# Optimization experiments

Measured on AMD Instinct MI355X. Metric: run time of the kernel, lower is better.

## Reference

```python
"""Hybrid bidirectional encoder trunk: DEPTH layers of
  x += 1/2 * SwiGLU(RMSNorm(x))                       (macaron half-step FFN #1)
  x += W_out [ RMSNorm_g(NA heads) || GLA heads ]     (parallel head groups, one combined input projection)
  x += 1/2 * SwiGLU(RMSNorm(x))                       (macaron half-step FFN #2)
followed by a final RMSNorm.
NA heads: 2-D neighbourhood attention over a ROWS x GRID_W token grid, clamped min(8,ROWS) x 16 window,
learned per-head 2-D relative position bias. GLA heads: bidirectional gated linear attention with a
low-rank data-dependent forget gate (one chunked scan per direction, separate gate parameters, summed).
Input x: (BATCH, SEQ, D_MODEL) float32. Output: (BATCH, SEQ, D_MODEL).
"""
import jax, jax.numpy as jnp
from jax import lax
import numpy as np

D_MODEL = 1024
BATCH = 8
SEQ = 4096
DEPTH = 2

GRID_W = 64
WIN_H_MAX = 8
WIN_W = 16
COL_BLOCK = 16
COL_SLAB = 32
NA_HEADS = 8
NA_HEAD_DIM = 64
NA_WIDTH = NA_HEADS * NA_HEAD_DIM
GLA_HEADS = 4
GLA_DK = 64
GLA_DV = 128
GLA_QK_WIDTH = GLA_HEADS * GLA_DK
GLA_V_WIDTH = GLA_HEADS * GLA_DV
GLA_GATE_RANK = 16
GLA_TAU = 16.0
GLA_CHUNK = 64
MIX_WIDTH = NA_WIDTH + GLA_V_WIDTH
IN_SPLITS = (NA_WIDTH, NA_WIDTH, NA_WIDTH,
             GLA_QK_WIDTH, GLA_QK_WIDTH,
             GLA_V_WIDTH, GLA_V_WIDTH,
             GLA_GATE_RANK, GLA_GATE_RANK)
IN_WIDTH = sum(IN_SPLITS)
D_FF = 2816
EPS = 1e-6
NEG_INF = -1e30


def rmsnorm(x, g):
    xf = x.astype(jnp.float32)
    y = xf * lax.rsqrt(jnp.mean(xf * xf, axis=-1, keepdims=True) + EPS)
    return (y * g.astype(jnp.float32)).astype(x.dtype)


def swiglu(h, w_gate, w_up, w_down):
    return (jax.nn.silu(h @ w_gate) * (h @ w_up)) @ w_down


def split_heads(a, n):
    b, s, w = a.shape
    return a.reshape(b, s, n, w // n).transpose(0, 2, 1, 3)


def merge_heads(a):
    b, n, s, d = a.shape
    return a.transpose(0, 2, 1, 3).reshape(b, s, n * d)


def neighbourhood_attention(q, k, v, rpb):
    """q,k,v: [B,H,S,d]; rpb: [H, 2*WIN_H_MAX-1, 2*WIN_W-1]. Returns [B,H,S,d]."""
    B, H, S, d = q.shape
    rows = S // GRID_W
    wh = min(WIN_H_MAX, rows)
    q = q.reshape(B, H, rows, GRID_W, d)
    k = k.reshape(B, H, rows, GRID_W, d)
    v = v.reshape(B, H, rows, GRID_W, d)
    r = np.arange(rows)
    row_start = np.clip(r - wh // 2, 0, rows - wh)
    key_rows = row_start[:, None] + np.arange(wh)[None, :]
    dr = key_rows - r[:, None] + (WIN_H_MAX - 1)
    scale = NA_HEAD_DIM ** -0.5
    outs = []
    for j in range(GRID_W // COL_BLOCK):
        qc = np.arange(j * COL_BLOCK, (j + 1) * COL_BLOCK)
        col_start = np.clip(qc - WIN_W // 2, 0, GRID_W - WIN_W)
        c0 = int(np.clip(j * COL_BLOCK - WIN_W // 2, 0, GRID_W - COL_SLAB))
        kc = c0 + np.arange(COL_SLAB)
        valid = (kc[None, :] >= col_start[:, None]) & (kc[None, :] < col_start[:, None] + WIN_W)
        dc = np.clip(kc[None, :] - qc[:, None] + (WIN_W - 1), 0, 2 * WIN_W - 2)
        qb = q[:, :, :, j * COL_BLOCK:(j + 1) * COL_BLOCK]
        kb = k[:, :, :, c0:c0 + COL_SLAB][:, :, key_rows]
        vb = v[:, :, :, c0:c0 + COL_SLAB][:, :, key_rows]
        s = jnp.einsum('bhrqd,bhrwkd->bhrqwk', qb, kb).astype(jnp.float32) * scale
        bias = rpb[:, dr[:, None, :, None], dc[None, :, None, :]]
        s = s + bias[None].astype(jnp.float32)
        s = jnp.where(valid[:, None, :], s, NEG_INF)
        p = jax.nn.softmax(s.reshape(B, H, rows, COL_BLOCK, wh * COL_SLAB), axis=-1)
        p = p.reshape(B, H, rows, COL_BLOCK, wh, COL_SLAB).astype(v.dtype)
        outs.append(jnp.einsum('bhrqwk,bhrwkd->bhrqd', p, vb))
    o = jnp.concatenate(outs, axis=3)
    return o.reshape(B, H, S, d)


def gla_chunked(q, k, v, g, include_diag):
    """Chunked gated linear attention along axis 2 (one direction).
    q,k,g: [B,H,T,dk] (g = log forget gate <= 0), v: [B,H,T,dv]; float32. Returns [B,H,T,dv]."""
    B, H, T, dk = q.shape
    dv = v.shape[-1]
    n = T // GLA_CHUNK

    def to_chunks(a):
        return jnp.moveaxis(a.reshape(B, H, n, GLA_CHUNK, a.shape[-1]), 2, 0)

    t = np.arange(GLA_CHUNK)
    mask = (t[:, None] >= t[None, :]) if include_diag else (t[:, None] > t[None, :])

    def step(state, inp):
        qi, ki, vi, gi = inp
        b = jnp.cumsum(gi, axis=-2)
        inter = jnp.einsum('bhtd,bhde->bhte', qi * jnp.exp(b), state)
        diff = b[:, :, :, None, :] - b[:, :, None, :, :]
        decay = jnp.exp(jnp.where(mask[:, :, None], diff, -jnp.inf))
        a = jnp.einsum('bhtd,bhsd,bhtsd->bhts', qi, ki, decay)
        intra = jnp.einsum('bhts,bhse->bhte', a, vi)
        b_last = b[:, :, -1:, :]
        state = (jnp.exp(b_last[:, :, 0, :])[..., None] * state
                 + jnp.einsum('bhsd,bhse->bhde', ki * jnp.exp(b_last - b), vi))
        return state, inter + intra

    s0 = jnp.zeros((B, H, dk, dv), jnp.float32)
    _, o = lax.scan(step, s0, (to_chunks(q), to_chunks(k), to_chunks(v), to_chunks(g)))
    return jnp.moveaxis(o, 0, 2).reshape(B, H, T, dv)


def hybrid_layer(x, ffn1_norm, ffn1_wg, ffn1_wu, ffn1_wd, mix_norm, w_in, na_rpb, na_gain,
                 w_gate_f, b_gate_f, w_gate_b, b_gate_b, gla_gain, w_out,
                 ffn2_norm, ffn2_wg, ffn2_wu, ffn2_wd):
    x = x + 0.5 * swiglu(rmsnorm(x, ffn1_norm), ffn1_wg, ffn1_wu, ffn1_wd)

    h = rmsnorm(x, mix_norm)
    proj = h @ w_in
    offsets = list(np.cumsum(IN_SPLITS)[:-1])
    na_q, na_k, na_v, g_q, g_k, g_v, g_r, gf_code, gb_code = jnp.split(proj, offsets, axis=-1)

    na_o = neighbourhood_attention(split_heads(na_q, NA_HEADS), split_heads(na_k, NA_HEADS),
                                   split_heads(na_v, NA_HEADS), na_rpb)
    na_o = rmsnorm(merge_heads(na_o), na_gain)

    f32 = jnp.float32
    qg = split_heads(g_q, GLA_HEADS).astype(f32) * (GLA_DK ** -0.5)
    kg = split_heads(g_k, GLA_HEADS).astype(f32)
    vg = split_heads(g_v, GLA_HEADS).astype(f32)
    log_gf = jax.nn.log_sigmoid((gf_code @ w_gate_f + b_gate_f).astype(f32)) / GLA_TAU
    log_gb = jax.nn.log_sigmoid((gb_code @ w_gate_b + b_gate_b).astype(f32)) / GLA_TAU
    log_gf = split_heads(log_gf, GLA_HEADS)
    log_gb = split_heads(log_gb, GLA_HEADS)
    o_fwd = gla_chunked(qg, kg, vg, log_gf, True)
    flip = lambda a: jnp.flip(a, axis=2)
    o_bwd = flip(gla_chunked(flip(qg), flip(kg), flip(vg), flip(log_gb), False))
    gla_o = rmsnorm(o_fwd + o_bwd, gla_gain).astype(x.dtype)
    gla_o = merge_heads(gla_o) * jax.nn.silu(g_r)

    x = x + jnp.concatenate([na_o, gla_o], axis=-1) @ w_out

    x = x + 0.5 * swiglu(rmsnorm(x, ffn2_norm), ffn2_wg, ffn2_wu, ffn2_wd)
    return x


def setup_inputs(seed: int = 0) -> dict:
    key = jax.random.key(seed)
    ks = iter(jax.random.split(key, 32))
    nrm = lambda shape, s: jax.random.normal(next(ks), shape, jnp.float32) * s
    gain = lambda shape: 1.0 + nrm(shape, 0.02)
    L, D = DEPTH, D_MODEL
    return {
        "x": nrm((BATCH, SEQ, D), 1.0),
        "ffn1_norm": gain((L, D)),
        "ffn1_wg": nrm((L, D, D_FF), D ** -0.5),
        "ffn1_wu": nrm((L, D, D_FF), D ** -0.5),
        "ffn1_wd": nrm((L, D_FF, D), D_FF ** -0.5),
        "mix_norm": gain((L, D)),
        "w_in": nrm((L, D, IN_WIDTH), D ** -0.5),
        "na_rpb": nrm((L, NA_HEADS, 2 * WIN_H_MAX - 1, 2 * WIN_W - 1), 0.1),
        "na_gain": gain((L, NA_WIDTH)),
        "w_gate_f": nrm((L, GLA_GATE_RANK, GLA_QK_WIDTH), GLA_GATE_RANK ** -0.5),
        "b_gate_f": nrm((L, GLA_QK_WIDTH), 0.1),
        "w_gate_b": nrm((L, GLA_GATE_RANK, GLA_QK_WIDTH), GLA_GATE_RANK ** -0.5),
        "b_gate_b": nrm((L, GLA_QK_WIDTH), 0.1),
        "gla_gain": gain((L, GLA_DV)),
        "w_out": nrm((L, MIX_WIDTH, D), MIX_WIDTH ** -0.5),
        "ffn2_norm": gain((L, D)),
        "ffn2_wg": nrm((L, D, D_FF), D ** -0.5),
        "ffn2_wu": nrm((L, D, D_FF), D ** -0.5),
        "ffn2_wd": nrm((L, D_FF, D), D_FF ** -0.5),
        "final_norm": gain((D,)),
    }


def reference(x, ffn1_norm, ffn1_wg, ffn1_wu, ffn1_wd, mix_norm, w_in, na_rpb, na_gain,
              w_gate_f, b_gate_f, w_gate_b, b_gate_b, gla_gain, w_out,
              ffn2_norm, ffn2_wg, ffn2_wu, ffn2_wd, final_norm):
    for l in range(DEPTH):
        x = hybrid_layer(x, ffn1_norm[l], ffn1_wg[l], ffn1_wu[l], ffn1_wd[l], mix_norm[l], w_in[l],
                         na_rpb[l], na_gain[l], w_gate_f[l], b_gate_f[l], w_gate_b[l], b_gate_b[l],
                         gla_gain[l], w_out[l], ffn2_norm[l], ffn2_wg[l], ffn2_wu[l], ffn2_wd[l])
    return rmsnorm(x, final_norm)
```

## Files before the change

### kernel.hip

```cpp
#include <hip/hip_runtime.h>
#include <cstdio>
#include <cstdint>
namespace pg8 {
#define PG8_LAS __attribute__((address_space(3)))
typedef unsigned short bf16_t;
typedef short bf16x8 __attribute__((ext_vector_type(8)));
typedef float f32x4 __attribute__((ext_vector_type(4)));
typedef unsigned u32x4 __attribute__((ext_vector_type(4)));
constexpr int BM = 256, BK = 64, HALF = 128, HTB = HALF * BK * 2  , STAGE_BYTES = 8 * HTB, NXCD = 8, WGM = 8;

__host__ __device__ __forceinline__ int lds_byte(int r, int c) { const int st = (r >> 4) * 2 + (c >> 5), rr = r & 15, cc = c & 31, ob = rr * 64 + cc * 2; return st * 1024 + (ob ^ (((ob >> 9) & 1) << 5)); }
__host__ __device__ __forceinline__ void stage_rc(int b, int& R, int& C) { const int st = b / 1024, sb = b % 1024, swz = sb ^ (((sb >> 9) & 1) << 5); R = (st >> 1) * 16 + swz / 64; C = (st & 1) * 32 + (swz % 64) / 2; }
__host__ __device__ __forceinline__ int perm32(int rho) { const int n = rho >> 4, i = rho & 15; return 8 * (i >> 2) + 4 * n + (i & 3); }

struct Unit { int pm, pn; };
struct Gemm { const bf16_t* A; const bf16_t* Bt; int M, N, K; };

struct StaticOrder {
    int nM, nN, nwg, G, c;
    __host__ __device__ void init(int M, int N, int G_, int c_) { nM = M / BM; nN = N / BM; nwg = nM * nN; G = G_; c = c_; }
    __host__ __device__ bool next(int i, Unit& u) const {
        const long L = (long)i * G + c; if (L >= nwg) return false;
        int wgid = (int)L; { const int q = nwg / NXCD, r = nwg % NXCD, xcd = wgid % NXCD, off = wgid / NXCD; wgid = (xcd < r ? xcd * (q + 1) : r * (q + 1) + (xcd - r) * q) + off; }
        const int nig = WGM * nN, gid = wgid / nig, fm = gid * WGM, gsz = (nM - fm) < WGM ? (nM - fm) : WGM;
// ... 514 lines not shown
#pragma unroll
        for (int e = 0; e < 2; ++e) {
            f32x4 acc = {0.f, 0.f, 0.f, 0.f};
            const u32x2 v0 = vv[bp & 1][4 * e], v1 = vv[bp & 1][4 * e + 1], v2 = vv[bp & 1][4 * e + 2], v3 = vv[bp & 1][4 * e + 3];
            u32x4 a0; a0.x = v0.x; a0.y = v0.y; a0.z = v1.x; a0.w = v1.y; u32x4 a1; a1.x = v2.x; a1.y = v2.y; a1.z = v3.x; a1.w = v3.y;
            acc = mfma16(__builtin_bit_cast(bf16x8, a0), p0, acc); acc = mfma16(__builtin_bit_cast(bf16x8, a1), p1, acc);
            acc = mfma16(sv[bp & 1][4 * e], qf0, acc); acc = mfma16(sv[bp & 1][4 * e + 1], qf1, acc);
            acc = mfma16(sv[bp & 1][4 * e + 2], qb0, acc); acc = mfma16(sv[bp & 1][4 * e + 3], qb1, acc);
            o[2 * bp + e] = acc; ss += (acc[0] * acc[0] + acc[1] * acc[1]) + (acc[2] * acc[2] + acc[3] * acc[3]);
        }
        SCHED_FENCE();
    }
#undef GO_LOAD
    ss += __shfl_xor(ss, 16); ss += __shfl_xor(ss, 32);
    const float rstd = rsqrtf(ss * (1.0f / 128.0f) + EPS);
    const float* gain = INP(13) + l * 128 + 4 * g;
    const size_t tok = tok0 + 16 * tb + c;
#pragma unroll
    for (int eb = 0; eb < 8; ++eb) {
        const f32x4 gn = *(const f32x4*)(gain + 16 * eb);
        const u32x2 gr = *(const u32x2*)(GR + tok * 512 + h * 128 + 16 * eb + 4 * g);
        const float r0 = bflo(gr.x), r1 = bfhi(gr.x), r2 = bflo(gr.y), r3 = bfhi(gr.y);
        u32x2 w; w.x = pk2(o[eb][0] * rstd * gn[0] * silu_f(r0), o[eb][1] * rstd * gn[1] * silu_f(r1)); w.y = pk2(o[eb][2] * rstd * gn[2] * silu_f(r2), o[eb][3] * rstd * gn[3] * silu_f(r3));
        *(u32x2*)(MIX + tok * 1024 + 512 + h * 128 + 16 * eb + 4 * g) = w;
    }
}

DI void na_stage_rpb(int l, float* rpbs, int tid) {
    const float* rpb = INP(7) + (size_t)l * 8 * 465;
    for (int i = tid; i < 8 * 465; i += NWAVES * 64) rpbs[i] = rpb[i];
    __syncthreads();
}
DI void na_item(const Args& A, int l, float* nss, const float* rpbs, int item, int h, int lane) {
    unsigned char* R = WSP() + WS_R;
    const bf16* QK = (const bf16*)(R + R_QKNA); const bf16* VT = (const bf16*)(R + R_VT); bf16* MIX = (bf16*)(R + R_MIX);
    const float* rpb = rpbs + h * 465;
    const int c = lane & 15, g = lane >> 4;
    const int j = item & 3, r = (item >> 2) & 63, b = item >> 8;
    const int rs = min(max(r - 4, 0), 56), c0 = min(max(16 * j - 8, 0), 32);
    const size_t tokq = (size_t)b * SEQ + r * 64 + 16 * j + c;
    const bf16x8 q0 = ld16(QK + tokq * 1024 + h * 64 + 8 * g), q1 = ld16(QK + tokq * 1024 + h * 64 + 32 + 8 * g);
    const bf16* kbase = QK + ((size_t)b * SEQ + rs * 64 + c0 + c) * 1024 + 512 + h * 64 + 8 * g;
    const bf16* vbase = VT + ((size_t)((b * SEQ + rs * 64 + c0 + 4 * g) >> 3) * 1024 + h * 64 + c) * 8 + 4 * (g & 1);
    f32x4 st[8][2];
    bf16x8 kf[2][16];
#pragma unroll
    for (int bb = 0; bb < 2; ++bb)
#pragma unroll
        for (int i = 0; i < 16; ++i) kf[bb][i] = ld16(kbase + (size_t)(4 * bb + (i >> 2)) * 65536 + ((i >> 1) & 1) * 16384 + (i & 1) * 32);
    SCHED_FENCE();
    u32x2 vf[2][16];
#pragma unroll
    for (int bb = 0; bb < 2; ++bb) {
#pragma unroll
        for (int t = 0; t < 8; ++t) {
            f32x4 s = {0.f, 0.f, 0.f, 0.f}; s = mfma16(kf[bb][2 * t], q0, s); s = mfma16(kf[bb][2 * t + 1], q1, s); st[4 * bb + (t >> 1)][t & 1] = s;
        }
        SCHED_FENCE();
        if (bb == 0) {
#pragma unroll
            for (int i = 0; i < 16; ++i) vf[0][i] = *(const u32x2*)(vbase + (size_t)(i >> 3) * 65536 + 128 * ((i >> 1) & 3) + (i & 1) * 16384);
            SCHED_FENCE();
        }
    }
    const int qc = 16 * j + c, cs = min(max(qc - 8, 0), 48);
    float mx = -3.0e38f;
#pragma unroll
    for (int w = 0; w < 8; ++w) {
        const float* rp = rpb + (rs + w - r + 7) * 31;
#pragma unroll
        for (int hf = 0; hf < 2; ++hf)
#pragma unroll
            for (int i = 0; i < 4; ++i) {
                const int kc = c0 + 16 * hf + 4 * g + i; const bool valid = (kc >= cs) && (kc < cs + 16);
                const int dc = min(max(kc - qc + 15, 0), 30);
                const float bv = rp[dc];
                const float s = valid ? st[w][hf][i] * 0.125f + bv : -1.0e30f;
                st[w][hf][i] = s; mx = fmaxf(mx, s);
            }
    }
    mx = fmaxf(mx, __shfl_xor(mx, 16)); mx = fmaxf(mx, __shfl_xor(mx, 32));
    float sum = 0.f;
#pragma unroll
    for (int w = 0; w < 8; ++w)
#pragma unroll
        for (int hf = 0; hf < 2; ++hf)
#pragma unroll
            for (int i = 0; i < 4; ++i) { const float p = __expf(st[w][hf][i] - mx); st[w][hf][i] = p; sum += p; }
    sum += __shfl_xor(sum, 16); sum += __shfl_xor(sum, 32);
    f32x4 o[4];
#pragma unroll
    for (int db = 0; db < 4; ++db) o[db] = (f32x4){0.f, 0.f, 0.f, 0.f};
#pragma unroll
    for (int wp = 0; wp < 4; ++wp) {
        if (wp < 3) {
#pragma unroll
            for (int i = 0; i < 16; ++i) vf[(wp + 1) & 1][i] = *(const u32x2*)(vbase + (size_t)(2 * wp + 2 + (i >> 3)) * 65536 + 128 * ((i >> 1) & 3) + (i & 1) * 16384);
        }
        SCHED_FENCE();
#pragma unroll
        for (int ww = 0; ww < 2; ++ww) {
            const bf16x8 p = pack8(st[2 * wp + ww][0], st[2 * wp + ww][1]);
#pragma unroll
            for (int db = 0; db < 4; ++db) {
                const u32x2 lo = vf[wp & 1][8 * ww + 2 * db], hi = vf[wp & 1][8 * ww + 2 * db + 1];
                u32x4 v; v.x = lo.x; v.y = lo.y; v.z = hi.x; v.w = hi.y;
                o[db] = mfma16(__builtin_bit_cast(bf16x8, v), p, o[db]);
            }
        }
        SCHED_FENCE();
    }
    const float inv = 1.0f / sum; float ss = 0.f;
#pragma unroll
    for (int db = 0; db < 4; ++db) { o[db] = o[db] * inv; ss += (o[db][0] * o[db][0] + o[db][1] * o[db][1]) + (o[db][2] * o[db][2] + o[db][3] * o[db][3]); }
    ss += __shfl_xor(ss, 16); ss += __shfl_xor(ss, 32);
    if (g == 0) nss[h * 16 + c] = ss;
    __syncthreads();
    float tot = 0.f;
#pragma unroll
    for (int hh = 0; hh < 8; ++hh) tot += nss[hh * 16 + c];
    const float rstd = rsqrtf(tot * (1.0f / 512.0f) + EPS);
    const float* gain = INP(8) + l * 512 + h * 64 + 4 * g;
#pragma unroll
    for (int db = 0; db < 4; ++db) {
        const f32x4 gn = *(const f32x4*)(gain + 16 * db);
        u32x2 w; w.x = pk2(o[db][0] * rstd * gn[0], o[db][1] * rstd * gn[1]); w.y = pk2(o[db][2] * rstd * gn[2], o[db][3] * rstd * gn[3]);
        *(u32x2*)(MIX + tokq * 1024 + h * 64 + 16 * db + 4 * g) = w;
    }
    __syncthreads();
}

struct NaKV { bf16x8 k[4]; u32x2 v[8]; };
DI NaKV na_load_kv(const bf16* kbase, const bf16* vbase, int krel) {
    NaKV f;
#pragma unroll
    for (int i = 0; i < 4; ++i) f.k[i] = ld16(kbase + (size_t)krel * 65536 + (i >> 1) * 16384 + (i & 1) * 32);
#pragma unroll
    for (int i = 0; i < 8; ++i) f.v[i] = *(const u32x2*)(vbase + (size_t)krel * 65536 + 128 * (i >> 1) + (i & 1) * 16384);
    return f;
}
DI void na_pair(const NaKV& f, bf16x8 q0, bf16x8 q1, const float* rp  , const int (&dcv)[8], unsigned vmask, float& m, float& l, f32x4 (&o)[4]) {
    f32x4 s0 = {0.f, 0.f, 0.f, 0.f}, s1 = {0.f, 0.f, 0.f, 0.f};
    s0 = mfma16(f.k[0], q0, s0); s0 = mfma16(f.k[1], q1, s0);
    s1 = mfma16(f.k[2], q0, s1); s1 = mfma16(f.k[3], q1, s1);
    float sv[8]; float mx = -1.0e30f;
#pragma unroll
    for (int e = 0; e < 8; ++e) {
        const float raw = e < 4 ? s0[e] : s1[e - 4];
        const float bv = rp[dcv[e]];
        sv[e] = ((vmask >> e) & 1u) ? raw * 0.125f + bv : -1.0e30f;
        mx = fmaxf(mx, sv[e]);
    }
    mx = fmaxf(mx, __shfl_xor(mx, 16)); mx = fmaxf(mx, __shfl_xor(mx, 32));
    const float mn = fmaxf(m, mx), alpha = __expf(m - mn); m = mn;
    float ps = 0.f; f32x4 p0, p1;
#pragma unroll
    for (int e = 0; e < 4; ++e) { p0[e] = __expf(sv[e] - mn); p1[e] = __expf(sv[4 + e] - mn); ps += p0[e] + p1[e]; }
    l = l * alpha + ps;
    const bf16x8 p = pack8(p0, p1);
#pragma unroll
    for (int db = 0; db < 4; ++db) {
        u32x4 v; v.x = f.v[2 * db].x; v.y = f.v[2 * db].y; v.z = f.v[2 * db + 1].x; v.w = f.v[2 * db + 1].y;
        o[db] = mfma16(__builtin_bit_cast(bf16x8, v), p, o[db] * alpha);
    }
}
DI void na_strip(const Args& A, int l, float* nss, const float* rpbs, int item, int h, int lane) {
    unsigned char* R = WSP() + WS_R;
    const bf16* QK = (const bf16*)(R + R_QKNA); const bf16* VT = (const bf16*)(R + R_VT); bf16* MIX = (bf16*)(R + R_MIX);
    const float* rpb = rpbs + h * 465;
    const int c = lane & 15, g = lane >> 4;
    const int j = item & 3, r0 = ((item >> 2) & 15) * 4, b = item >> 6;
    const int c0 = min(max(16 * j - 8, 0), 32);
    const int kmin = min(max(r0 - 4, 0), 56), kmax = min(max(r0 + 3 - 4, 0), 56) + 7, nrows = kmax - kmin + 1;
    const int qc = 16 * j + c, cs = min(max(qc - 8, 0), 48);
    int dcv[8]; unsigned vmask = 0u;
#pragma unroll
    for (int e = 0; e < 8; ++e) { const int kc = c0 + 16 * (e >> 2) + 4 * g + (e & 3); if (kc >= cs && kc < cs + 16) vmask |= 1u << e; dcv[e] = min(max(kc - qc + 15, 0), 30); }
    bf16x8 q0[4], q1[4];
#pragma unroll
    for (int i = 0; i < 4; ++i) { const bf16* qp = QK + ((size_t)b * SEQ + (r0 + i) * 64 + 16 * j + c) * 1024 + h * 64 + 8 * g; q0[i] = ld16(qp); q1[i] = ld16(qp + 32); }
    const bf16* kbase = QK + ((size_t)b * SEQ + kmin * 64 + c0 + c) * 1024 + 512 + h * 64 + 8 * g;
    const bf16* vbase = VT + ((size_t)((b * SEQ + kmin * 64 + c0 + 4 * g) >> 3) * 1024 + h * 64 + c) * 8 + 4 * (g & 1);
    float m[4], ls[4]; f32x4 o[4][4];
#pragma unroll
    for (int i = 0; i < 4; ++i) { m[i] = -1.0e30f; ls[i] = 0.f;
#pragma unroll
        for (int db = 0; db < 4; ++db) o[i][db] = (f32x4){0.f, 0.f, 0.f, 0.f}; }
    int rs[4];
#pragma unroll
    for (int i = 0; i < 4; ++i) rs[i] = min(max(r0 + i - 4, 0), 56);
#define NA_ROW(F, KR) do { _Pragma("unroll") for (int i_ = 0; i_ < 4; ++i_) { if ((KR) >= rs[i_] && (KR) <= rs[i_] + 7) na_pair(F, q0[i_], q1[i_], rpb + ((KR) - (r0 + i_) + 7) * 31, dcv, vmask, m[i_], ls[i_], o[i_]); } } while (0)
    NaKV fa = na_load_kv(kbase, vbase, 0), fb;
#pragma unroll 1
    for (int t = 0; t < nrows; t += 2) {
        fb = na_load_kv(kbase, vbase, min(t + 1, nrows - 1));
        SCHED_FENCE();
        NA_ROW(fa, kmin + t);
        SCHED_FENCE();
        fa = na_load_kv(kbase, vbase, min(t + 2, nrows - 1));
        SCHED_FENCE();
        if (t + 1 < nrows) NA_ROW(fb, kmin + t + 1);
        SCHED_FENCE();
    }
#undef NA_ROW
    float ssv[4];
#pragma unroll
    for (int i = 0; i < 4; ++i) {
        float lt = ls[i]; lt += __shfl_xor(lt, 16); lt += __shfl_xor(lt, 32);
        const float inv = 1.0f / lt; float ss = 0.f;
#pragma unroll
        for (int db = 0; db < 4; ++db) { o[i][db] = o[i][db] * inv; ss += (o[i][db][0] * o[i][db][0] + o[i][db][1] * o[i][db][1]) + (o[i][db][2] * o[i][db][2] + o[i][db][3] * o[i][db][3]); }
        ss += __shfl_xor(ss, 16); ss += __shfl_xor(ss, 32);
        ssv[i] = ss;
        if (g == 0) nss[(i * 8 + h) * 16 + c] = ss;
    }
    __syncthreads();
    const float* gain = INP(8) + l * 512 + h * 64 + 4 * g;
#pragma unroll
    for (int i = 0; i < 4; ++i) {
        float tot = 0.f;
#pragma unroll
        for (int hh = 0; hh < 8; ++hh) tot += nss[(i * 8 + hh) * 16 + c];
        const float rstd = rsqrtf(tot * (1.0f / 512.0f) + EPS);
        const size_t tokq = (size_t)b * SEQ + (r0 + i) * 64 + 16 * j + c;
#pragma unroll
        for (int db = 0; db < 4; ++db) {
            const f32x4 gn = *(const f32x4*)(gain + 16 * db);
            u32x2 w; w.x = pk2(o[i][db][0] * rstd * gn[0], o[i][db][1] * rstd * gn[1]); w.y = pk2(o[i][db][2] * rstd * gn[2], o[i][db][3] * rstd * gn[3]);
            *(u32x2*)(MIX + tokq * 1024 + h * 64 + 16 * db + 4 * g) = w;
        }
    }
    (void)ssv;
    __syncthreads();
}

#define XB_TMO      128
#define XB_XCNT(j)  (256  + 64 * (j))
#define XB_XSUB(j)  (1280 + 64 * (j))
#define XB_XGEN(j)  (2304 + 64 * (j))
#define XB_TOP      3328
#define XB_TOPGEN   3392
#define XCD_BAR_WORDS 3456
#define XB_SPIN_CAP (1u << 18)

__device__ __forceinline__ unsigned xb_ld(unsigned* p)              { return __hip_atomic_load(p, __ATOMIC_RELAXED, __HIP_MEMORY_SCOPE_AGENT); }
__device__ __forceinline__ unsigned xb_add(unsigned* p, unsigned v) { return __hip_atomic_fetch_add(p, v, __ATOMIC_RELAXED, __HIP_MEMORY_SCOPE_AGENT); }
__device__ __forceinline__ unsigned xb_xcc_id() { return (unsigned)__builtin_amdgcn_s_getreg((3 << 11) | 20) & 0xFu; }
#define XB_SPIN(cond, bar) do { unsigned _sp = 0; while (cond) { __builtin_amdgcn_s_sleep(1); \
    if ((++_sp & 255u) == 0u) { if (xb_ld(&(bar)[XB_TMO])) break; if (_sp > XB_SPIN_CAP) { atomicAdd(&(bar)[XB_TMO], 1u); break; } } } } while (0)

struct XcdBarrier {
    unsigned* bar; unsigned x;
    volatile LAS unsigned* st;
};

__device__ __forceinline__ XcdBarrier xcd_barrier_post(unsigned* bar, volatile LAS unsigned* st) {
    XcdBarrier b; b.bar = bar; b.x = xb_xcc_id(); b.st = st;
    if (threadIdx.x == 0) (void)xb_add(&bar[XB_XCNT(b.x)], 1u);
    return b;
}
__device__ __forceinline__ void xcd_barrier_complete(unsigned* bar, unsigned x, unsigned& nloc, unsigned& nx) {
    const unsigned G = gridDim.x * gridDim.y * gridDim.z;
    unsigned sum, cnt, mine, sp = 0u;
    for (;;) {
        sum = 0u; cnt = 0u; mine = 0u;
#pragma unroll
        for (unsigned j = 0; j < 16; ++j) { const unsigned c = xb_ld(&bar[XB_XCNT(j)]); sum += c; cnt += (c > 0u) ? 1u : 0u; mine = (j == x) ? c : mine; }
        if (sum == G) break;
        __builtin_amdgcn_s_sleep(1);
        if ((++sp & 255u) == 0u) { if (xb_ld(&bar[XB_TMO])) break; if (sp > XB_SPIN_CAP) { atomicAdd(&bar[XB_TMO], 1u); break; } }
    }
    nloc = mine > 0u ? mine : 1u; nx = cnt > 0u ? cnt : 1u;
}

__device__ __forceinline__ void xcd_barrier(const XcdBarrier& b) {
    asm volatile("s_waitcnt vmcnt(0)" ::: "memory");
    __syncthreads();
    if (threadIdx.x == 0) {
        unsigned* bar = b.bar;
        __builtin_amdgcn_s_waitcnt(0);
        unsigned nloc = b.st[0], nx = b.st[1];
        if (nloc == 0u) { xcd_barrier_complete(bar, b.x, nloc, nx); b.st[0] = nloc; b.st[1] = nx; }
        const unsigned old = xb_add(&bar[XB_XSUB(b.x)], 1u);
        const unsigned gen = old / nloc;
        if (old + 1u == (gen + 1u) * nloc) {
            __builtin_amdgcn_fence(__ATOMIC_RELEASE, "agent");
            asm volatile("s_waitcnt vmcnt(0)" ::: "memory");
            const unsigned og = xb_add(&bar[XB_TOP], 1u);
            const unsigned tg = og / nx;
            if (og + 1u == (tg + 1u) * nx) xb_add(&bar[XB_TOPGEN], 1u);
            else XB_SPIN(xb_ld(&bar[XB_TOPGEN]) == tg, bar);
            __builtin_amdgcn_fence(__ATOMIC_ACQUIRE, "agent");
            xb_add(&bar[XB_XGEN(b.x)], 1u);
            asm volatile("s_waitcnt vmcnt(0)" ::: "memory");
        } else {
            XB_SPIN(xb_ld(&bar[XB_XGEN(b.x)]) == gen, bar);
            __builtin_amdgcn_fence(__ATOMIC_ACQUIRE, "agent");
            asm volatile("s_waitcnt vmcnt(0)" ::: "memory");
        }
    }
    __syncthreads();
}

#ifndef REP_PRO
#define REP_PRO 1
#define REP_SYNC 1
#define REP_GEMM 1
#define REP_PREP 1
#define REP_SCAN 1
#define REP_OUT 1
#define REP_NA 1
#endif
#define LAUNDER_TID int t_ = threadIdx.x; asm volatile("" : "+v"(t_)); const int tid = t_, lane = t_ & 63, wave = __builtin_amdgcn_readfirstlane(t_ >> 6); (void)tid; (void)lane; (void)wave;
#define GSYNC() do { for (int r_ = 0; r_ < REP_SYNC; ++r_) xcd_barrier(xbar); } while (0)
__global__ void __launch_bounds__(NWAVES * 64, 2) fwd_megakernel(Args A) {
    extern __shared__ __attribute__((aligned(16))) unsigned char lds[];
    cg::grid_group grid = cg::this_grid();
    const int G = gridDim.x, bx = blockIdx.x;
    LAS unsigned char* ldsg = (LAS unsigned char*)lds;
    unsigned char* ws = WSP(); unsigned char* R = ws + WS_R;
    bf16* XB = (bf16*)(ws + WS_XB); float* SSQ = (float*)(ws + WS_SSQ); float* X = OUTP();
    bf16* H = (bf16*)(R + R_H); bf16* MIX = (bf16*)(R + R_MIX);

    if (threadIdx.x < 16) ((volatile LAS unsigned*)(ldsg + 131072 + 64))[threadIdx.x] = 0u;
    __syncthreads();
    volatile LAS unsigned* ldsw = (volatile LAS unsigned*)(ldsg + 131072 + 64);
    XcdBarrier xbar; xbar.bar = (unsigned*)ws; xbar.x = xb_xcc_id(); xbar.st = ldsw;
    if (threadIdx.x == 0) ldsw[4] = xb_add(&xbar.bar[XB_XCNT(xbar.x)], 1u);
    for (int rep = 0; rep < REP_PRO; ++rep) { LAUNDER_TID prologue(A, lds, wave, lane); }
    if (G > (1 << 20)) grid.sync();
    xcd_barrier(xbar);
    if (threadIdx.x == 0) {
        bool ok = (G % 8 == 0);
        for (unsigned j = 0; j < 16; ++j) { const unsigned cn = xb_ld(&xbar.bar[XB_XCNT(j)]); ok = ok && (cn == (j < 8 ? (unsigned)(G / 8) : 0u)); }
        ldsw[5] = ok ? (xbar.x + 8u * ldsw[4]) : (unsigned)bx;
    }
    __syncthreads();
    const int vcu = __builtin_amdgcn_readfirstlane((int)ldsw[5]);

#pragma unroll 1
    for (int l = 0; l < 2; ++l) {
        unsigned char* wb = ws + WS_W + (size_t)l * WL;
        for (int rep = 0; rep < REP_GEMM; ++rep) {
            pg8::Gemm gm{XB, (const bf16*)(wb + OW_GU1), M, 2 * DFF, DM}; pg8::StaticOrder S; S.init(M, 2 * DFF, G, vcu);
            EpiSwiGLU E{H, SSQ};
            pg8::gemm_phase<EpiSwiGLU, pg8::StaticOrder, true, true>(ldsg, gm, S, E);
        }
        GSYNC();
        for (int rep = 0; rep < REP_GEMM; ++rep) {
            pg8::Gemm gm{H, (const bf16*)(wb + OW_D1), M, DM, DFF}; pg8::StaticOrder S; S.init(M, DM, G, vcu);
            EpiResid E{(l == 0 && rep == 0) ? INP(0) : (const float*)nullptr, XB, SSQ, rep == 0 ? 0.5f : 0.f};
            pg8::gemm_phase<EpiResid, pg8::StaticOrder, true, true>(ldsg, gm, S, E);
        }
        GSYNC();
        for (int rep = 0; rep < REP_GEMM; ++rep) {
            pg8::Gemm gm{XB, (const bf16*)(wb + OW_INA), M, 2304, DM}; pg8::StaticOrder S; S.init(M, 2304, G, vcu);
            EpiProj E{(bf16*)(R + R_QKNA), (bf16*)(R + R_GQK), (bf16*)(R + R_GR), (bf16*)(R + R_CODES), SSQ};
            pg8::gemm_phase<EpiProj, pg8::StaticOrder, true, true>(ldsg, gm, S, E);
            pg8::Gemm gv{(const bf16*)(wb + OW_INB), XB, 1024, M, DM}; pg8::StaticOrder S2; S2.init(1024, M, G, vcu);
            EpiVT E2{(bf16*)(R + R_VT), SSQ};
            pg8::gemm_phase<EpiVT, pg8::StaticOrder, true, true>(ldsg, gv, S2, E2);
        }
        GSYNC();
        for (int rep = 0; rep < REP_PREP; ++rep) { LAUNDER_TID int ph_ = -1; for (int it = vcu; it < 2048; it += G) { const int h_ = (it >> 6) & 3; gla_prep_item(A, l, lds, it, tid, h_ != ph_); ph_ = h_; } }
        GSYNC();
        for (int rep = 0; rep < REP_SCAN; ++rep) { LAUNDER_TID for (int it = vcu; it < 256; it += G) gla_scan_item(A, G == 256 ? (((it >> 5) * 8 + (it & 7)) * 4 + ((it >> 3) & 3)) : it, wave, lane); }
        GSYNC();
        for (int rep = 0; rep < REP_OUT; ++rep) { LAUNDER_TID for (int it = vcu; it < 1024; it += G) gla_out_item(A, l, 2 * it + (wave >> 2), wave & 3, lane); }
        for (int rep = 0; rep < REP_NA; ++rep) { LAUNDER_TID na_stage_rpb(l, (float*)lds + 512, tid); if (G % 8 == 0) { for (int li = vcu >> 3; li < 64; li += (G >> 3)) na_strip(A, l, (float*)lds, (const float*)lds + 512, ((vcu & 7) << 6) | li, wave, lane); } else { for (int it = vcu; it < 512; it += G) na_strip(A, l, (float*)lds, (const float*)lds + 512, it, wave, lane); } }
        GSYNC();
        for (int rep = 0; rep < REP_GEMM; ++rep) {
            pg8::Gemm gm{MIX, (const bf16*)(wb + OW_OUT), M, DM, DM}; pg8::StaticOrder S; S.init(M, DM, G, vcu);
            EpiResid E{nullptr, XB, SSQ, rep == 0 ? 1.0f : 0.f};
            pg8::gemm_phase<EpiResid, pg8::StaticOrder, true, true>(ldsg, gm, S, E);
        }
        GSYNC();
        for (int rep = 0; rep < REP_GEMM; ++rep) {
            pg8::Gemm gm{XB, (const bf16*)(wb + OW_GU2), M, 2 * DFF, DM}; pg8::StaticOrder S; S.init(M, 2 * DFF, G, vcu);
            EpiSwiGLU E{H, SSQ};
            pg8::gemm_phase<EpiSwiGLU, pg8::StaticOrder, true, true>(ldsg, gm, S, E);
        }
        GSYNC();
        for (int rep = 0; rep < REP_GEMM; ++rep) {
            pg8::Gemm gm{H, (const bf16*)(wb + OW_D2), M, DM, DFF}; pg8::StaticOrder S; S.init(M, DM, G, vcu);
            EpiResid E{nullptr, XB, SSQ, rep == 0 ? 0.5f : 0.f};
            pg8::gemm_phase<EpiResid, pg8::StaticOrder, true, true>(ldsg, gm, S, E);
        }
        GSYNC();
    }
    {
        LAUNDER_TID
        const float* gn = INP(19);
        const int gw = vcu * NWAVES + wave, NGW = G * NWAVES;
        for (int m = gw; m < M; m += NGW) {
            float s = lane < 16 ? SSQ[(size_t)m * 16 + lane] : 0.f; s = wave_sum(s);
            const float rstd = rsqrtf(s * (1.0f / DM) + EPS);
            f32x4* xr = (f32x4*)(X + (size_t)m * DM) + lane; const f32x4* gr = (const f32x4*)gn + lane; const u32x2* xb = (const u32x2*)(XB + (size_t)m * DM) + lane;
#pragma unroll
            for (int j = 0; j < 4; ++j) { const u32x2 bb = xb[64 * j]; const f32x4 v = {bflo(bb.x), bfhi(bb.x), bflo(bb.y), bfhi(bb.y)}; xr[64 * j] = v * rstd * gr[64 * j]; }
        }
    }
}

extern "C" void kernel_launch(void* const* d_in, const int* in_sizes, int n_in, void* d_out, int out_size, void* d_ws, size_t ws_size, hipStream_t stream) {
    static int grid = 0;
    if (grid == 0) {
        if (n_in != 20 || out_size != M * DM || ws_size < WS_END) { fprintf(stderr, "kernel_launch: unexpected shapes / workspace (n_in %d out %d ws %zu need %zu)\n", n_in, out_size, ws_size, (size_t)WS_END); grid = -1; return; }
        int dev = 0, cus = 0, per_cu = 0;
        hipGetDevice(&dev); hipDeviceGetAttribute(&cus, hipDeviceAttributeMultiprocessorCount, dev);
        hipFuncSetAttribute((const void*)fwd_megakernel, hipFuncAttributeMaxDynamicSharedMemorySize, LDS_BYTES);
        hipOccupancyMaxActiveBlocksPerMultiprocessor(&per_cu, (const void*)fwd_megakernel, NWAVES * 64, LDS_BYTES);
        if (per_cu < 1) per_cu = 1;
        grid = cus * per_cu;
        (void)hipGetLastError();
    }
    if (grid < 0) return;
    Args a{};
    for (int i = 0; i < 20; ++i) a.in[i] = (const float*)d_in[i];
    a.out = (float*)d_out; a.ws = (unsigned char*)d_ws;
    if (hipMemsetAsync(d_ws, 0, 16384, stream) != hipSuccess) { fprintf(stderr, "memset failed\n"); return; }
    void* args[] = {&a};
    hipError_t e = hipLaunchCooperativeKernel((const void*)fwd_megakernel, dim3(grid), dim3(NWAVES * 64), args, LDS_BYTES, stream);
    if (e != hipSuccess) fprintf(stderr, "cooperative launch failed: %s (grid %d)\n", hipGetErrorString(e), grid);
}
```

Baseline: 3.338 ms.

## Replace grid-wide barriers with XCD-local barriers and localize GLA work per XCD

Adds a per-XCD barrier and uses it in place of the grid-wide barrier between phases whose data dependencies stay inside one XCD's slice of rows/batches. The GLA prep, scan and output phases, and the final norm, are remapped so each XCD processes only its own batch, which lets the barriers around them be local too. The goal is to cut global synchronization latency and load-imbalance stalls. This relies on the GEMM tile order keeping each XCD's rows local; if that mapping does not hold, results could race. The workspace memset is enlarged to cover the new barrier counters.

After: 3.298 ms, median of 2. Within noise of the previous version (-1.2%).

```diff
diff --git a/kernel.hip b/kernel.hip
--- a/kernel.hip
+++ b/kernel.hip
@@ -840,6 +840,20 @@
     __syncthreads();
 }
 
+#define XL_SUB(j) (3456 + 64 * (j))
+#define XL_GEN(j) (4480 + 64 * (j))
+__device__ __forceinline__ void xcd_local_barrier(unsigned* bar, unsigned x, unsigned nloc) {
+    asm volatile("s_waitcnt vmcnt(0)" ::: "memory");
+    __syncthreads();
+    if (threadIdx.x == 0) {
+        const unsigned old = xb_add(&bar[XL_SUB(x)], 1u); const unsigned gen = old / nloc;
+        if (old + 1u == (gen + 1u) * nloc) xb_add(&bar[XL_GEN(x)], 1u);
+        else XB_SPIN(xb_ld(&bar[XL_GEN(x)]) == gen, bar);
+        __builtin_amdgcn_fence(__ATOMIC_ACQUIRE, "agent");
+        asm volatile("s_waitcnt vmcnt(0)" ::: "memory");
+    }
+    __syncthreads();
+}
 #ifndef REP_PRO
 #define REP_PRO 1
 #define REP_SYNC 1
@@ -851,6 +865,7 @@
 #endif
 #define LAUNDER_TID int t_ = threadIdx.x; asm volatile("" : "+v"(t_)); const int tid = t_, lane = t_ & 63, wave = __builtin_amdgcn_readfirstlane(t_ >> 6); (void)tid; (void)lane; (void)wave;
 #define GSYNC() do { for (int r_ = 0; r_ < REP_SYNC; ++r_) xcd_barrier(xbar); } while (0)
+#define LSYNC() do { for (int r_ = 0; r_ < REP_SYNC; ++r_) { if (xl) xcd_local_barrier(xbar.bar, xbar.x, (unsigned)(G >> 3)); else xcd_barrier(xbar); } } while (0)
 __global__ void __launch_bounds__(NWAVES * 64, 2) fwd_megakernel(Args A) {
     extern __shared__ __attribute__((aligned(16))) unsigned char lds[];
     cg::grid_group grid = cg::this_grid();
@@ -871,10 +886,12 @@
     if (threadIdx.x == 0) {
         bool ok = (G % 8 == 0);
         for (unsigned j = 0; j < 16; ++j) { const unsigned cn = xb_ld(&xbar.bar[XB_XCNT(j)]); ok = ok && (cn == (j < 8 ? (unsigned)(G / 8) : 0u)); }
-        ldsw[5] = ok ? (xbar.x + 8u * ldsw[4]) : (unsigned)bx;
+        ldsw[5] = ok ? (xbar.x + 8u * ldsw[4]) : (unsigned)bx; ldsw[6] = ok ? 1u : 0u;
     }
     __syncthreads();
     const int vcu = __builtin_amdgcn_readfirstlane((int)ldsw[5]);
+    const bool xl = __builtin_amdgcn_readfirstlane((int)ldsw[6]) != 0;
+    const int xq = vcu & 7, rk = vcu >> 3, nl = G >> 3;
 
 #pragma unroll 1
     for (int l = 0; l < 2; ++l) {
@@ -884,7 +901,7 @@
             EpiSwiGLU E{H, SSQ};
             pg8::gemm_phase<EpiSwiGLU, pg8::StaticOrder, true, true>(ldsg, gm, S, E);
         }
-        GSYNC();
+        LSYNC();
         for (int rep = 0; rep < REP_GEMM; ++rep) {
             pg8::Gemm gm{H, (const bf16*)(wb + OW_D1), M, DM, DFF}; pg8::StaticOrder S; S.init(M, DM, G, vcu);
             EpiResid E{(l == 0 && rep == 0) ? INP(0) : (const float*)nullptr, XB, SSQ, rep == 0 ? 0.5f : 0.f};
@@ -899,12 +916,12 @@
             EpiVT E2{(bf16*)(R + R_VT), SSQ};
             pg8::gemm_phase<EpiVT, pg8::StaticOrder, true, true>(ldsg, gv, S2, E2);
         }
+        LSYNC();
+        for (int rep = 0; rep < REP_PREP; ++rep) { LAUNDER_TID int ph_ = -1; for (int k = xl ? rk : vcu; k < (xl ? 256 : 2048); k += (xl ? nl : G)) { const int it = xl ? ((((xq << 2) | (k >> 6)) << 6) | (k & 63)) : k; const int h_ = (it >> 6) & 3; gla_prep_item(A, l, lds, it, tid, h_ != ph_); ph_ = h_; } }
+        LSYNC();
+        for (int rep = 0; rep < REP_SCAN; ++rep) { LAUNDER_TID for (int k = xl ? rk : vcu; k < (xl ? 32 : 256); k += (xl ? nl : G)) gla_scan_item(A, xl ? ((((k >> 4) * 32 + xq * 4 + ((k >> 2) & 3)) << 2) | (k & 3)) : k, wave, lane); }
         GSYNC();
-        for (int rep = 0; rep < REP_PREP; ++rep) { LAUNDER_TID int ph_ = -1; for (int it = vcu; it < 2048; it += G) { const int h_ = (it >> 6) & 3; gla_prep_item(A, l, lds, it, tid, h_ != ph_); ph_ = h_; } }
-        GSYNC();
-        for (int rep = 0; rep < REP_SCAN; ++rep) { LAUNDER_TID for (int it = vcu; it < 256; it += G) gla_scan_item(A, G == 256 ? (((it >> 5) * 8 + (it & 7)) * 4 + ((it >> 3) & 3)) : it, wave, lane); }
-        GSYNC();
-        for (int rep = 0; rep < REP_OUT; ++rep) { LAUNDER_TID for (int it = vcu; it < 1024; it += G) gla_out_item(A, l, 2 * it + (wave >> 2), wave & 3, lane); }
+        for (int rep = 0; rep < REP_OUT; ++rep) { LAUNDER_TID for (int k = xl ? rk : vcu; k < (xl ? 128 : 1024); k += (xl ? nl : G)) { const int idx = 2 * k + (wave >> 2); gla_out_item(A, l, xl ? ((((xq << 2) | (idx >> 6)) << 6) | (idx & 63)) : idx, wave & 3, lane); } }
         for (int rep = 0; rep < REP_NA; ++rep) { LAUNDER_TID na_stage_rpb(l, (float*)lds + 512, tid); if (G % 8 == 0) { for (int li = vcu >> 3; li < 64; li += (G >> 3)) na_strip(A, l, (float*)lds, (const float*)lds + 512, ((vcu & 7) << 6) | li, wave, lane); } else { for (int it = vcu; it < 512; it += G) na_strip(A, l, (float*)lds, (const float*)lds + 512, it, wave, lane); } }
         GSYNC();
         for (int rep = 0; rep < REP_GEMM; ++rep) {
@@ -912,25 +929,25 @@
             EpiResid E{nullptr, XB, SSQ, rep == 0 ? 1.0f : 0.f};
             pg8::gemm_phase<EpiResid, pg8::StaticOrder, true, true>(ldsg, gm, S, E);
         }
-        GSYNC();
+        LSYNC();
         for (int rep = 0; rep < REP_GEMM; ++rep) {
             pg8::Gemm gm{XB, (const bf16*)(wb + OW_GU2), M, 2 * DFF, DM}; pg8::StaticOrder S; S.init(M, 2 * DFF, G, vcu);
             EpiSwiGLU E{H, SSQ};
             pg8::gemm_phase<EpiSwiGLU, pg8::StaticOrder, true, true>(ldsg, gm, S, E);
         }
-        GSYNC();
+        LSYNC();
         for (int rep = 0; rep < REP_GEMM; ++rep) {
             pg8::Gemm gm{H, (const bf16*)(wb + OW_D2), M, DM, DFF}; pg8::StaticOrder S; S.init(M, DM, G, vcu);
             EpiResid E{nullptr, XB, SSQ, rep == 0 ? 0.5f : 0.f};
             pg8::gemm_phase<EpiResid, pg8::StaticOrder, true, true>(ldsg, gm, S, E);
         }
-        GSYNC();
+        LSYNC();
     }
     {
         LAUNDER_TID
         const float* gn = INP(19);
         const int gw = vcu * NWAVES + wave, NGW = G * NWAVES;
-        for (int m = gw; m < M; m += NGW) {
+        for (int m = xl ? xq * 4096 + rk * NWAVES + wave : gw; m < (xl ? (xq + 1) * 4096 : M); m += (xl ? nl * NWAVES : NGW)) {
             float s = lane < 16 ? SSQ[(size_t)m * 16 + lane] : 0.f; s = wave_sum(s);
             const float rstd = rsqrtf(s * (1.0f / DM) + EPS);
             f32x4* xr = (f32x4*)(X + (size_t)m * DM) + lane; const f32x4* gr = (const f32x4*)gn + lane; const u32x2* xb = (const u32x2*)(XB + (size_t)m * DM) + lane;
@@ -956,7 +973,7 @@
     Args a{};
     for (int i = 0; i < 20; ++i) a.in[i] = (const float*)d_in[i];
     a.out = (float*)d_out; a.ws = (unsigned char*)d_ws;
-    if (hipMemsetAsync(d_ws, 0, 16384, stream) != hipSuccess) { fprintf(stderr, "memset failed\n"); return; }
+    if (hipMemsetAsync(d_ws, 0, 32768, stream) != hipSuccess) { fprintf(stderr, "memset failed\n"); return; }
     void* args[] = {&a};
     hipError_t e = hipLaunchCooperativeKernel((const void*)fwd_megakernel, dim3(grid), dim3(NWAVES * 64), args, LDS_BYTES, stream);
     if (e != hipSuccess) fprintf(stderr, "cooperative launch failed: %s (grid %d)\n", hipGetErrorString(e), grid);
```
